# Performance work log

Measured on AMD Instinct MI355X. Metric: run time of the kernel, lower is better.

The kernel has to match this reference:

```python
import math
import jax, jax.numpy as jnp
from jax import lax
import numpy as np

D_MODEL = 1024
BATCH = 16
SEQ = 256
DEPTH = 2
DEC_BATCH = 8
DEC_SEQ = 2048
PAST_LEN = 256

GRID_W = 64
D_FF = 2816
N_MOD = 9
EPS = 1e-6
N_DIR = 2
CONV_W = 4
CHUNK = 64
SSM_HEADS = 8
SSM_HEAD_DIM = 64
SSM_INNER = SSM_HEADS * SSM_HEAD_DIM
SSM_GROUPS = 2
SSM_STATE = 64
SSM_CONV_DIM = SSM_INNER + 2 * SSM_GROUPS * SSM_STATE
ATTN_HEADS = 8
KV_HEADS = 2
HEAD_DIM = 64
ATTN_INNER = ATTN_HEADS * HEAD_DIM
ROPE_THETA = 10000.0
Q_BLOCK = 128
DN_HEADS = 8
DN_HEAD_DIM = 64
DN_INNER = DN_HEADS * DN_HEAD_DIM
LRU_BLOCKS = 8
LRU_BLOCK_DIM = 64
LRU_WIDTH = LRU_BLOCKS * LRU_BLOCK_DIM
LRU_C = 8.0
N_BRANCH = 4
BRANCH_W = 512
IN_SIZES = (SSM_INNER, SSM_CONV_DIM, N_DIR * SSM_HEADS,
            ATTN_INNER, KV_HEADS * HEAD_DIM, KV_HEADS * HEAD_DIM,
            DN_INNER, DN_INNER, DN_INNER, N_DIR * DN_HEADS, N_DIR * DN_HEADS, DN_INNER,
            LRU_WIDTH, LRU_WIDTH,
            N_BRANCH * D_MODEL)
N_IN = sum(IN_SIZES)


def _rms_norm(x, g):
    xf = x.astype(jnp.float32)
    y = xf * lax.rsqrt(jnp.mean(xf * xf, axis=-1, keepdims=True) + EPS)
    return (y * g.astype(jnp.float32)).astype(x.dtype)


def _l2_norm(x):
    xf = x.astype(jnp.float32)
    return xf * lax.rsqrt(jnp.sum(xf * xf, axis=-1, keepdims=True) + EPS)


def _rev(z):
    return jnp.flip(z, axis=1)


def _adaln(cvec, w, b):
    return (jax.nn.silu(cvec) @ w + b).reshape(cvec.shape[0], N_MOD, D_MODEL)


def _swiglu(x, w13, w2):
    g, u = jnp.split(x @ w13, 2, axis=-1)
    return (jax.nn.silu(g) * u) @ w2


def _depthwise_conv(x, w, b):
    t = x.shape[1]
    lp = CONV_W // 2
    xp = jnp.pad(x, ((0, 0), (lp, CONV_W - 1 - lp), (0, 0)))
    out = b
    for j in range(CONV_W):
        out = out + w[j] * xp[:, j:j + t]
    return out


def _axial_rope(rows):
    n_freq = HEAD_DIM // 4
    inv = ROPE_THETA ** (-jnp.arange(n_freq, dtype=jnp.float32) / n_freq)
    row = jnp.repeat(jnp.arange(rows, dtype=jnp.float32), GRID_W)
    col = jnp.tile(jnp.arange(GRID_W, dtype=jnp.float32), rows)
    ang = jnp.stack([row[:, None] * inv, col[:, None] * inv], axis=1)
    return jnp.cos(ang), jnp.sin(ang)


def _apply_rope(x, cos, sin):
    b, t, h, d = x.shape
    xr = x.astype(jnp.float32).reshape(b, t, h, 2, 2, d // 4)
    x1, x2 = xr[..., 0, :], xr[..., 1, :]
    c = cos[None, :, None]
    s = sin[None, :, None]
    y = jnp.stack([x1 * c - x2 * s, x1 * s + x2 * c], axis=-2)
    return y.reshape(b, t, h, d).astype(x.dtype)


def _block_attention(q, k, v):
    b, t, h, d = q.shape
    g = h // KV_HEADS
    nb = t // Q_BLOCK
    qb = jnp.moveaxis(q.astype(jnp.float32).reshape(b, nb, Q_BLOCK, KV_HEADS, g, d), 1, 0)
    kf = k.astype(jnp.float32)
    vf = v.astype(jnp.float32)
    scale = d ** -0.5

    def attend(qblk):
        s = jnp.einsum('bqkgd,bskd->bkgqs', qblk, kf) * scale
        pr = jax.nn.softmax(s, axis=-1)
        return jnp.einsum('bkgqs,bskd->bqkgd', pr, vf)

    o = lax.map(attend, qb)
    return jnp.moveaxis(o, 0, 1).reshape(b, t, h, d)


def _ssd_scan(x, dt, a, bm, cm, h0):
    bsz, t, nh, hp = x.shape
    ns = bm.shape[-1]
    nc = t // CHUNK
    xc = x.astype(jnp.float32).reshape(bsz, nc, CHUNK, nh, hp)
    dtc = dt.astype(jnp.float32).reshape(bsz, nc, CHUNK, nh)
    bc = bm.astype(jnp.float32).reshape(bsz, nc, CHUNK, nh, ns)
    cc = cm.astype(jnp.float32).reshape(bsz, nc, CHUNK, nh, ns)
    acum = jnp.cumsum(dtc * a.astype(jnp.float32), axis=2)
    mask = jnp.tril(jnp.ones((CHUNK, CHUNK), dtype=bool))[None, None, :, :, None]
    seg = acum[:, :, :, None, :] - acum[:, :, None, :, :]
    decay = jnp.exp(jnp.where(mask, seg, -jnp.inf))
    scores = jnp.einsum('bcihn,bcjhn->bcijh', cc, bc) * decay * dtc[:, :, None, :, :]
    y_intra = jnp.einsum('bcijh,bcjhp->bcihp', scores, xc)
    w_end = jnp.exp(acum[:, :, -1:, :] - acum) * dtc
    chunk_states = jnp.einsum('bcjh,bcjhn,bcjhp->bchpn', w_end, bc, xc)
    chunk_decay = jnp.exp(acum[:, :, -1, :])

    def step(h, inp):
        s, d = inp
        return d[:, :, None, None] * h + s, h

    h_last, h_prev = lax.scan(step, h0.astype(jnp.float32),
                              (jnp.moveaxis(chunk_states, 1, 0), jnp.moveaxis(chunk_decay, 1, 0)))
    h_prev = jnp.moveaxis(h_prev, 0, 1)
    y_inter = jnp.einsum('bcihn,bchpn->bcihp', cc, h_prev) * jnp.exp(acum)[..., None]
    return (y_intra + y_inter).reshape(bsz, t, nh, hp), h_last


def _delta_scan(q, k, v, g, beta, s0):
    bsz, t, nh, dk = q.shape
    dv = v.shape[-1]
    nc = t // CHUNK

    def chunks(z):
        z = jnp.moveaxis(z.astype(jnp.float32), 2, 1)
        return z.reshape(bsz, nh, nc, CHUNK, *z.shape[3:])

    q = chunks(q) * dk ** -0.5
    k = chunks(k)
    v = chunks(v)
    g = chunks(g)
    beta = chunks(beta)
    gc = jnp.cumsum(g, axis=-1)
    incl = jnp.tril(jnp.ones((CHUNK, CHUNK), dtype=bool))
    strict = jnp.tril(jnp.ones((CHUNK, CHUNK), dtype=bool), k=-1)
    decay = jnp.exp(jnp.where(incl, gc[..., :, None] - gc[..., None, :], -jnp.inf))
    kb = k * beta[..., None]
    m = jnp.where(strict, jnp.einsum('bhcik,bhcjk->bhcij', kb, k) * decay, 0.0)
    eye = jnp.eye(CHUNK, dtype=jnp.float32)
    rhs = jnp.concatenate([v * beta[..., None], kb * jnp.exp(gc)[..., None]], axis=-1)
    sol = lax.linalg.triangular_solve(m + eye, rhs, left_side=True, lower=True, unit_diagonal=True)
    u, w = sol[..., :dv], sol[..., dv:]
    qk = jnp.where(incl, jnp.einsum('bhcik,bhcjk->bhcij', q, k) * decay, 0.0)
    qg = q * jnp.exp(gc)[..., None]
    kdec = k * jnp.exp(gc[..., -1:] - gc)[..., None]
    gl = jnp.exp(gc[..., -1])

    def step(s, inp):
        u_c, w_c, qk_c, qg_c, kd_c, gl_c = inp
        v_new = u_c - jnp.einsum('bhik,bhkv->bhiv', w_c, s)
        o = jnp.einsum('bhik,bhkv->bhiv', qg_c, s) + jnp.einsum('bhij,bhjv->bhiv', qk_c, v_new)
        s = s * gl_c[..., None, None] + jnp.einsum('bhjk,bhjv->bhkv', kd_c, v_new)
        return s, o

    xs = (jnp.moveaxis(u, 2, 0), jnp.moveaxis(w, 2, 0), jnp.moveaxis(qk, 2, 0),
          jnp.moveaxis(qg, 2, 0), jnp.moveaxis(kdec, 2, 0), jnp.moveaxis(gl, 2, 0))
    s_last, o = lax.scan(step, s0.astype(jnp.float32), xs)
    o = jnp.moveaxis(o, 0, 2).reshape(bsz, nh, t, dv)
    return jnp.moveaxis(o, 1, 2), s_last


def _linear_scan(a, b, h0):
    def comb(l, r):
        return (l[0] * r[0], r[0] * l[1] + r[1])

    acum, bcum = lax.associative_scan(comb, (a, b), axis=1)
    h = acum * h0.astype(jnp.float32)[:, None] + bcum
    return h, h[:, -1]


def _token_mix(xn, p, rope, ctx):
    bsz, t, _ = xn.shape
    f32 = jnp.float32
    proj = xn @ p['w_in']
    splits = np.cumsum(IN_SIZES)[:-1]
    (z_a, xbc_a, dt_a, q_b, k_b, v_b, q_c, k_c, v_c, beta_c, a_c, gate_c,
     x_d, y_d, gate_raw) = jnp.split(proj, splits, axis=-1)
    if ctx is None:
        ssm_f = jnp.zeros((bsz, SSM_HEADS, SSM_HEAD_DIM, SSM_STATE), f32)
        ssm_b = ssm_f
        dn_f = jnp.zeros((bsz, DN_HEADS, DN_HEAD_DIM, DN_HEAD_DIM), f32)
        dn_b = dn_f
        lru_f = jnp.zeros((bsz, LRU_WIDTH), f32)
        lru_b = lru_f
    else:
        ck, cv, ssm_f, ssm_b, dn_f, dn_b, lru_f, lru_b = ctx

    xbc = jax.nn.silu(_depthwise_conv(xbc_a, p['ssm_conv_w'], p['ssm_conv_b']))
    rep = SSM_HEADS // SSM_GROUPS
    xs = xbc[..., :SSM_INNER].reshape(bsz, t, SSM_HEADS, SSM_HEAD_DIM)
    gn = SSM_GROUPS * SSM_STATE
    bm = jnp.repeat(xbc[..., SSM_INNER:SSM_INNER + gn].reshape(bsz, t, SSM_GROUPS, SSM_STATE), rep, axis=2)
    cm = jnp.repeat(xbc[..., SSM_INNER + gn:].reshape(bsz, t, SSM_GROUPS, SSM_STATE), rep, axis=2)
    dt = jax.nn.softplus(dt_a.reshape(bsz, t, N_DIR, SSM_HEADS).astype(f32) + p['ssm_dt_bias'])
    a_ssm = -jnp.exp(p['ssm_a_log'].astype(f32))
    y_f, ssm_f_new = _ssd_scan(xs, dt[:, :, 0], a_ssm[0], bm, cm, ssm_f)
    y_bk, ssm_b_new = _ssd_scan(_rev(xs), _rev(dt[:, :, 1]), a_ssm[1], _rev(bm), _rev(cm), ssm_b)
    y = y_f + _rev(y_bk) + p['ssm_d'].astype(f32)[:, None] * xs
    o_a = _rms_norm(y.reshape(bsz, t, SSM_INNER) * jax.nn.silu(z_a.astype(f32)), p['ssm_norm'])

    q = _rms_norm(q_b.reshape(bsz, t, ATTN_HEADS, HEAD_DIM), p['attn_q_norm'])
    k = _rms_norm(k_b.reshape(bsz, t, KV_HEADS, HEAD_DIM), p['attn_k_norm'])
    v = v_b.reshape(bsz, t, KV_HEADS, HEAD_DIM)
    if ctx is None:
        o_b = _block_attention(q, k, v)
    else:
        cos, sin = rope
        q = _apply_rope(q, cos, sin)
        k_lat = _apply_rope(k, cos, sin)
# ... rest of the reference not shown
```

## Files before the change

### kernel.hip

```cpp
#include <hip/hip_runtime.h>
#include <hip/hip_bf16.h>
#include <hip/hip_cooperative_groups.h>
#include <cstdio>
namespace cg = cooperative_groups;

typedef __attribute__((ext_vector_type(8))) short bf16x8;
typedef __attribute__((ext_vector_type(4))) float f32x4;
typedef unsigned short bfu;

constexpr int NTOK = 20480, NCTX = 4096, DM = 1024, DFF = 2816, NINP = 9264, NPROJ = 5168, LDP = 5376;
#ifndef REP_GEMM
#define REP_GEMM 1
#endif
#ifndef REP_SCAN
#define REP_SCAN 1
#endif
constexpr int NTHREADS = 512;
constexpr int LDS_BYTES = 131072;
constexpr int C_Z = 0, C_XBC = 512, C_DT = 1280, C_QB = 1296, C_KB = 1808, C_VB = 1936, C_QC = 2064,
              C_BETA = 3600, C_AC = 3616, C_GC = 3632, C_XD = 4144, C_YD = 4656;
constexpr int C_MRG = 2064;
constexpr size_t O_NK = 20971520, O_NV = 22020096, O_SSM = 23068672, O_DELTA = 25165824, O_LRU = 27262976;
constexpr size_t WS_W13A = 0;
constexpr size_t WS_W2A = WS_W13A + (size_t)5632 * 1024 * 2;
// ... 320 lines not shown
      for (int i = 0; i < MI; i++) ra0[i] = *(const u32x4*)(ap + (size_t)i * 64 * lda + ko_);
#pragma unroll
      for (int i = 0; i < 2; i++) rb0[i] = *(const u32x4*)(bp + (size_t)i * 64 * ldb + ko_);
    }
  {
      const int ko_ = (1) << 6;
#pragma unroll
      for (int i = 0; i < MI; i++) ra1[i] = *(const u32x4*)(ap + (size_t)i * 64 * lda + ko_);
#pragma unroll
      for (int i = 0; i < 2; i++) rb1[i] = *(const u32x4*)(bp + (size_t)i * 64 * ldb + ko_);
    }
  {
#pragma unroll
      for (int i = 0; i < MI; i++) *(u32x4*)(lds + st_off + i * 64 * 128) = ra0[i];
#pragma unroll
      for (int i = 0; i < 2; i++) *(u32x4*)(lds + BM * 128 + st_off + i * 64 * 128) = rb0[i];
    }
  __syncthreads();
#pragma unroll 1
  for (int kt = 0; kt < nk; kt += 2) {
    {
      const int ko_ = ((kt + 2 < nk) ? kt + 2 : kt) << 6;
#pragma unroll
      for (int i = 0; i < MI; i++) ra0[i] = *(const u32x4*)(ap + (size_t)i * 64 * lda + ko_);
#pragma unroll
      for (int i = 0; i < 2; i++) rb0[i] = *(const u32x4*)(bp + (size_t)i * 64 * ldb + ko_);
    }
    gemm_compute<MI>(lds, fa_off, fb_off, lq, sw, acc);
    {
#pragma unroll
      for (int i = 0; i < MI; i++) *(u32x4*)((lds + STAGE) + st_off + i * 64 * 128) = ra1[i];
#pragma unroll
      for (int i = 0; i < 2; i++) *(u32x4*)((lds + STAGE) + BM * 128 + st_off + i * 64 * 128) = rb1[i];
    }
    __syncthreads();
    {
      const int ko_ = ((kt + 3 < nk) ? kt + 3 : kt) << 6;
#pragma unroll
      for (int i = 0; i < MI; i++) ra1[i] = *(const u32x4*)(ap + (size_t)i * 64 * lda + ko_);
#pragma unroll
      for (int i = 0; i < 2; i++) rb1[i] = *(const u32x4*)(bp + (size_t)i * 64 * ldb + ko_);
    }
    gemm_compute<MI>(lds + STAGE, fa_off, fb_off, lq, sw, acc);
    if (kt + 2 < nk) {
#pragma unroll
      for (int i = 0; i < MI; i++) *(u32x4*)(lds + st_off + i * 64 * 128) = ra0[i];
#pragma unroll
      for (int i = 0; i < 2; i++) *(u32x4*)(lds + BM * 128 + st_off + i * 64 * 128) = rb0[i];
    }
    __syncthreads();
  }
}

template <int MI>
__device__ __forceinline__ void gemm_main_ring(const bfu* __restrict__ A, int lda, const bfu* __restrict__ Bt, int ldb,
                                          int K, f32x4 (&acc)[MI][4], char* lds) {
  constexpr int BM = 64 * MI;
  constexpr int STAGE = (BM + 128) * 128;
  const int tid = tid_(), lane = tid & 63, w = tid >> 6, wm = w >> 1, wn = w & 1;
  const int lrow = tid >> 3, lch = tid & 7;
  const bfu* ap = A + (size_t)lrow * lda + lch * 8;
  const bfu* bp = Bt + (size_t)lrow * ldb + lch * 8;
  const int st_off = lrow * 128 + ((lch ^ ((lrow >> 1) & 7)) << 4);
  const int sw = (lane & 15) >> 1, lq = lane >> 4;
  const int fa_off = (wm * 16 * MI + (lane & 15)) * 128;
  const int fb_off = BM * 128 + (wn * 64 + (lane & 15)) * 128;
  u32x4 ra0[MI], rb0[2], ra1[MI], rb1[2], ra2[MI], rb2[2], ra3[MI], rb3[2];
  const int nk = K >> 6;
#define GL(RA, RB, T)                                                                                         \
  {                                                                                                           \
    const int ko_ = (((T) < nk) ? (T) : 0) << 6;                                                              \
    _Pragma("unroll") for (int i = 0; i < MI; i++) RA[i] = *(const u32x4*)(ap + (size_t)i * 64 * lda + ko_);  \
    _Pragma("unroll") for (int i = 0; i < 2; i++) RB[i] = *(const u32x4*)(bp + (size_t)i * 64 * ldb + ko_);   \
  }
#define GS(RA, RB, SB)                                                                                        \
  {                                                                                                           \
    _Pragma("unroll") for (int i = 0; i < MI; i++) *(u32x4*)((SB) + st_off + i * 64 * 128) = RA[i];           \
    _Pragma("unroll") for (int i = 0; i < 2; i++) *(u32x4*)((SB) + BM * 128 + st_off + i * 64 * 128) = RB[i]; \
  }
  __syncthreads();
  GL(ra0, rb0, 0);
  GL(ra1, rb1, 1);
  GL(ra2, rb2, 2);
  GS(ra0, rb0, lds);
  __syncthreads();
#pragma unroll 1
  for (int kt = 0; kt < nk; kt += 4) {
    GL(ra3, rb3, kt + 3);
    gemm_compute<MI>(lds, fa_off, fb_off, lq, sw, acc);
    GS(ra1, rb1, lds + STAGE);
    __syncthreads();
    GL(ra0, rb0, kt + 4);
    gemm_compute<MI>(lds + STAGE, fa_off, fb_off, lq, sw, acc);
    GS(ra2, rb2, lds);
    __syncthreads();
    GL(ra1, rb1, kt + 5);
    gemm_compute<MI>(lds, fa_off, fb_off, lq, sw, acc);
    GS(ra3, rb3, lds + STAGE);
    __syncthreads();
    GL(ra2, rb2, kt + 6);
    gemm_compute<MI>(lds + STAGE, fa_off, fb_off, lq, sw, acc);
    if (kt + 4 < nk) GS(ra0, rb0, lds);
    __syncthreads();
  }
#undef GL
#undef GS
}

__device__ __forceinline__ void gemm2_compute(const char* sb, int fa_off, int fb_off, int lq, int sw, f32x4 (&acc)[4][8]) {
#pragma unroll
  for (int ks = 0; ks < 2; ks++) {
    const int ch = ((ks * 4 + lq) ^ sw) << 4;
    bf16x8 af[4], bfr[8];
#pragma unroll
    for (int mi = 0; mi < 4; mi++) af[mi] = *(const bf16x8*)(sb + fa_off + mi * 16 * 128 + ch);
#pragma unroll
    for (int ni = 0; ni < 8; ni++) bfr[ni] = *(const bf16x8*)(sb + fb_off + ni * 16 * 128 + ch);
#pragma unroll
    for (int mi = 0; mi < 4; mi++)
#pragma unroll
      for (int ni = 0; ni < 8; ni++)
        acc[mi][ni] = __builtin_amdgcn_mfma_f32_16x16x32_bf16(bfr[ni], af[mi], acc[mi][ni], 0, 0, 0);
  }
}
__device__ __forceinline__ void gemm_main2(const bfu* __restrict__ A, int lda, const bfu* __restrict__ Bt, int ldb, int K,
                                           f32x4 (&acc)[4][8], char* lds) {
  constexpr int STAGE = 512 * 128;
  const int tid = tid_(), lane = tid & 63, w = tid >> 6, wm = w >> 1, wn = w & 1;
  const int lrow = tid >> 3, lch = tid & 7;
  const bfu* ap = A + (size_t)lrow * lda + lch * 8;
  const bfu* bp = Bt + (size_t)lrow * ldb + lch * 8;
  const int st_off = lrow * 128 + ((lch ^ ((lrow >> 1) & 7)) << 4);
  const int sw = (lane & 15) >> 1, lq = lane >> 4;
  const int fa_off = (wm * 64 + (lane & 15)) * 128;
  const int fb_off = 256 * 128 + (wn * 128 + (lane & 15)) * 128;
  u32x4 ra0[4], rb0[4], ra1[4], rb1[4];
  const int nk = K >> 6;
  __syncthreads();
#pragma unroll
  for (int i = 0; i < 4; i++) ra0[i] = *(const u32x4*)(ap + (size_t)i * 64 * lda);
#pragma unroll
  for (int i = 0; i < 4; i++) rb0[i] = *(const u32x4*)(bp + (size_t)i * 64 * ldb);
#pragma unroll
  for (int i = 0; i < 4; i++) ra1[i] = *(const u32x4*)(ap + (size_t)i * 64 * lda + 64);
#pragma unroll
  for (int i = 0; i < 4; i++) rb1[i] = *(const u32x4*)(bp + (size_t)i * 64 * ldb + 64);
#pragma unroll
  for (int i = 0; i < 4; i++) *(u32x4*)(lds + st_off + i * 64 * 128) = ra0[i];
#pragma unroll
  for (int i = 0; i < 4; i++) *(u32x4*)(lds + 256 * 128 + st_off + i * 64 * 128) = rb0[i];
  __syncthreads();
#pragma unroll 1
  for (int kt = 0; kt < nk; kt += 2) {
    {
      const int ko = ((kt + 2 < nk) ? kt + 2 : kt) << 6;
#pragma unroll
      for (int i = 0; i < 4; i++) ra0[i] = *(const u32x4*)(ap + (size_t)i * 64 * lda + ko);
#pragma unroll
      for (int i = 0; i < 4; i++) rb0[i] = *(const u32x4*)(bp + (size_t)i * 64 * ldb + ko);
    }
    gemm2_compute(lds, fa_off, fb_off, lq, sw, acc);
// ... 122 lines not shown
}

__device__ __forceinline__ void phase_gemm_win(const Params& p, char* lds) {
  const bfu* A = ws_bf(p, WS_XN);
  const bfu* W = ws_bf(p, WS_WIN);
  bfu* proj = ws_bf(p, WS_PROJ);
  float* ctrl = (float*)(p.ws + WS_CTRL);
  const int lane = tid_() & 63, w = tid_() >> 6, wm = w >> 1, wn = w & 1;
  const int nM = NTOK / 256, nN = LDP / 256;
  for (int t = blockIdx.x; t < nM * nN; t += gridDim.x) {
    int tm, tn;
    remap_tile(t, nM, nN, tm, tn);
    f32x4 acc[4][8];
#pragma unroll
    for (int mi = 0; mi < 4; mi++)
#pragma unroll
      for (int ni = 0; ni < 8; ni++) acc[mi][ni] = f32x4{0.f, 0.f, 0.f, 0.f};
    gemm_main2(A + (size_t)tm * 256 * 1024, 1024, W + (size_t)tn * 256 * 1024, 1024, 1024, acc, lds);
#pragma unroll
    for (int ni = 0; ni < 8; ni++) {
      const int cb = tn * 256 + wn * 128 + ni * 16;
      const int col = cb + (lane >> 4) * 4;
      int cc = -1;
      if (cb == C_DT) cc = (lane >> 4) * 4;
      else if (cb == C_BETA) cc = 16 + (lane >> 4) * 4;
      else if (cb == C_AC) cc = 32 + (lane >> 4) * 4;
#pragma unroll
      for (int mi = 0; mi < 4; mi++) {
        const int row = tm * 256 + wm * 64 + mi * 16 + (lane & 15);
        uint2 pk; pk.x = pack2(acc[mi][ni][0], acc[mi][ni][1]); pk.y = pack2(acc[mi][ni][2], acc[mi][ni][3]);
        *(uint2*)(proj + (size_t)row * LDP + col) = pk;
        if (cc >= 0) *(float4*)(ctrl + (size_t)row * 48 + cc) = make_float4(acc[mi][ni][0], acc[mi][ni][1], acc[mi][ni][2], acc[mi][ni][3]);
      }
    }
  }
}

__device__ __forceinline__ void phase_gemm_merge(const Params& p, char* lds) {
  const bfu* XN = ws_bf(p, WS_XN);
  const bfu* WG = ws_bf(p, WS_WG);
  const bfu* WB = ws_bf(p, WS_WBR);
  bfu* proj = ws_bf(p, WS_PROJ);
  const int lane = tid_() & 63, w = tid_() >> 6, wm = w >> 1, wn = w & 1;
  const int nM = NTOK / 128, nN = 8;
  for (int t = blockIdx.x; t < nM * nN; t += gridDim.x) {
    int tm, tn;
    remap_tile(t, nM, nN, tm, tn);
    f32x4 mrg[2][4];
    zero_acc<2>(mrg);
#pragma unroll 1
    for (int n = 0; n < 4; n++) {
      f32x4 g[2][4], a[2][4];
      zero_acc<2>(g);
      gemm_main_ring<2>(XN + (size_t)tm * 128 * 1024, 1024, WG + (size_t)(n * 1024 + tn * 128) * 1024, 1024, 1024, g, lds);
      zero_acc<2>(a);
      gemm_main_ring<2>(proj + (size_t)tm * 128 * LDP + (n == 0 ? C_Z : n == 1 ? C_QB : n == 2 ? C_GC : C_YD), LDP, WB + (size_t)(n * 1024 + tn * 128) * 512, 512, 512, a, lds);
#pragma unroll
      for (int mi = 0; mi < 2; mi++)
#pragma unroll
        for (int ni = 0; ni < 4; ni++)
#pragma unroll
          for (int j = 0; j < 4; j++) mrg[mi][ni][j] += sigmoidf_(g[mi][ni][j]) * a[mi][ni][j];
    }
#pragma unroll
    for (int mi = 0; mi < 2; mi++)
#pragma unroll
      for (int ni = 0; ni < 4; ni++) {
        const int row = tm * 128 + wm * 32 + mi * 16 + (lane & 15);
        const int col = tn * 128 + wn * 64 + ni * 16 + (lane >> 4) * 4;
        uint2 pk; pk.x = pack2(mrg[mi][ni][0], mrg[mi][ni][1]); pk.y = pack2(mrg[mi][ni][2], mrg[mi][ni][3]);
        *(uint2*)(proj + (size_t)row * LDP + C_MRG + col) = pk;
      }
  }
}

__device__ __forceinline__ void phase_prep(const Params& p, int l) {
  const int lane = tid_() & 63, w = tid_() >> 6;
  bfu* proj = ws_bf(p, WS_PROJ);
  const float gq = p.in[I_QN][l * 64 + lane], gk = p.in[I_KN][l * 64 + lane];
  const float* rc = (const float*)(p.ws + WS_ROPE);
  const float* rs = rc + 1024;
  for (int row = blockIdx.x * 8 + w; row < NTOK; row += gridDim.x * 8) {
    const bool lat = row >= NCTX;
    const int t = lat ? ((row - NCTX) & 2047) : (row & 255);
    float cs = 1.f, sn = 0.f;
    if (lat) {
      int pos = (lane < 32) ? (t >> 6) : (t & 63);
      cs = rc[pos * 16 + (lane & 15)];
      sn = rs[pos * 16 + (lane & 15)];
    }
    const bool hi = (lane >> 4) & 1;
    for (int hv = 0; hv < 10; hv++) {
      bfu* ptr = proj + (size_t)row * LDP + (hv < 8 ? C_QB + hv * 64 : C_KB + (hv - 8) * 64) + lane;
      float x = bf2f(*ptr);
      float ss = wave_sum(x * x);
      float y = x * rsqrtf(ss * (1.f / 64.f) + 1e-6f) * (hv < 8 ? gq : gk);
      float o = y;
      if (lat) {
        float pr = __shfl_xor(y, 16, 64);
        o = hi ? (pr * sn + y * cs) : (y * cs - pr * sn);
      }
      *ptr = f2bf(o);
      if (!lat && hv >= 8) {
        int b = row >> 8;
        size_t idx = ((((size_t)b * 2 + l) * 256 + t) * 2 + (hv - 8)) * 64 + lane;
        p.out[O_NK + idx] = y;
        p.out[O_NV + idx] = bf2f(proj[(size_t)row * LDP + C_VB + (hv - 8) * 64 + lane]);
      }
    }
  }
}

__device__ __forceinline__ void conv8(const bfu* proj, int row0, int T, int tt, int col, const float* cw, int cwld,
                                      int cidx, const float* cb, float* o) {
  float4 b0 = *(const float4*)(cb + cidx), b1 = *(const float4*)(cb + cidx + 4);
  o[0] = b0.x; o[1] = b0.y; o[2] = b0.z; o[3] = b0.w; o[4] = b1.x; o[5] = b1.y; o[6] = b1.z; o[7] = b1.w;
#pragma unroll
  for (int j = 0; j < 4; j++) {
    int t2 = tt + j - 2;
    if (t2 >= 0 && t2 < T) {
      uint4 xv = *(const uint4*)(proj + (size_t)(row0 + t2) * LDP + col);
      float x[8];
      unpack8(xv, x);
      float4 w0 = *(const float4*)(cw + j * cwld + cidx), w1 = *(const float4*)(cw + j * cwld + cidx + 4);
      o[0] += w0.x * x[0]; o[1] += w0.y * x[1]; o[2] += w0.z * x[2]; o[3] += w0.w * x[3];
      o[4] += w1.x * x[4]; o[5] += w1.y * x[5]; o[6] += w1.z * x[6]; o[7] += w1.w * x[7];
    }
  }
}

__device__ __forceinline__ void scan_out(const float* ol, bfu* bufy, int row0, int ts, int dir, int t8, int colbase,
                                         bool second) {
  const int s = t8 >> 3, dc = t8 & 7;
  const int tt = dir ? ts + 31 - s : ts + s;
  float f[8];
  float4 a = *(const float4*)(ol + s * 64 + dc * 8), b = *(const float4*)(ol + s * 64 + dc * 8 + 4);
  f[0] = a.x; f[1] = a.y; f[2] = a.z; f[3] = a.w; f[4] = b.x; f[5] = b.y; f[6] = b.z; f[7] = b.w;
  bfu* dst = bufy + (size_t)(row0 + tt) * 512 + colbase + dc * 8;
  if (second) {
    float e[8];
    unpack8(*(const uint4*)dst, e);
#pragma unroll
    for (int i = 0; i < 8; i++) f[i] += e[i];
  }
  *(uint4*)dst = pack8(f);
}

typedef float f32x2 __attribute__((ext_vector_type(2)));
__device__ __forceinline__ float quad_sum(float v) {
  v += __int_as_float(__builtin_amdgcn_update_dpp(0, __float_as_int(v), 0xB1, 0xF, 0xF, true));
  v += __int_as_float(__builtin_amdgcn_update_dpp(0, __float_as_int(v), 0x4E, 0xF, 0xF, true));
  return v;
}
__device__ __forceinline__ float oct_sum(float v) {
  v = quad_sum(v);
  v = DPP_ADD(v, 0x141);
  return v;
}
__device__ __forceinline__ void load_taps(const bfu* proj, int row0, int T, int tt, int col, uint4 (&raw)[4]) {
#pragma unroll
  for (int j = 0; j < 4; j++) {
    int t2 = tt + j - 2;
    raw[j] = (t2 >= 0 && t2 < T) ? *(const uint4*)(proj + (size_t)(row0 + t2) * LDP + col) : make_uint4(0, 0, 0, 0);
  }
}
__device__ __forceinline__ void conv_lds(const uint4 (&raw)[4], const float* cwl, int dc, float* o) {
  {
    float4 b0 = *(const float4*)(cwl + 4 * 64 + dc * 8), b1 = *(const float4*)(cwl + 4 * 64 + dc * 8 + 4);
    o[0] = b0.x; o[1] = b0.y; o[2] = b0.z; o[3] = b0.w; o[4] = b1.x; o[5] = b1.y; o[6] = b1.z; o[7] = b1.w;
  }
#pragma unroll
  for (int j = 0; j < 4; j++) {
    float x[8];
    unpack8(raw[j], x);
    float4 w0 = *(const float4*)(cwl + j * 64 + dc * 8), w1 = *(const float4*)(cwl + j * 64 + dc * 8 + 4);
    o[0] += w0.x * x[0]; o[1] += w0.y * x[1]; o[2] += w0.z * x[2]; o[3] += w0.w * x[3];
    o[4] += w1.x * x[4]; o[5] += w1.y * x[5]; o[6] += w1.z * x[6]; o[7] += w1.w * x[7];
  }
}
__device__ __forceinline__ void ld16(const float* src, f32x2 (&d)[8]) {
#pragma unroll
  for (int i = 0; i < 4; i++) {
    float4 a = *(const float4*)(src + i * 4);
    d[2 * i] = f32x2{a.x, a.y};
    d[2 * i + 1] = f32x2{a.z, a.w};
  }
}

typedef __attribute__((ext_vector_type(16))) float f32x16;
#define MFMA32(a, b, c) __builtin_amdgcn_mfma_f32_32x32x16_bf16((a), (b), (c), 0, 0, 0)
__device__ __forceinline__ int crow32(int r, int hi) { return (r & 3) + 8 * (r >> 2) + 4 * hi; }
__device__ __forceinline__ void st16bf(bfu* dst, const f32x2 (&S)[8]) {
  float f[16];
#pragma unroll
  for (int i = 0; i < 8; i++) { f[2 * i] = S[i].x; f[2 * i + 1] = S[i].y; }
  *(uint4*)dst = pack8(f);
  *(uint4*)(dst + 8) = pack8(f + 8);
}
// ... 12 lines not shown
  const int b = lat ? seq - 16 : seq, T = lat ? 2048 : 256, row0 = lat ? NCTX + b * 2048 : b * 256;
  char* dbase = lds + dir * 59776;
  float* vl = (float*)dbase;
  float* Ml = (float*)(dbase + 8192);
  bfu* kdT = (bfu*)(dbase + 12800);
  float* ol = (float*)(dbase + 17920);
  bfu* qb = (bfu*)(dbase + 26112), *kb = (bfu*)(dbase + 30720), *s0t = (bfu*)(dbase + 35328), *vnt = (bfu*)(dbase + 44544),
      *qkb = (bfu*)(dbase + 49664);
  float* bl = (float*)(dbase + 52224), *egc = bl + 32, *gcm = bl + 64, *wl = bl + 96;
  float* cwl = (float*)(dbase + 52736);
  const bfu* proj = ws_bf(p, WS_PROJ);
  const float* ctrl = (const float*)(p.ws + WS_CTRL);
  bfu* bufy = ws_bf(p, WS_BUFY) + (size_t)1 * NTOK * 512;
  const int s_ld = t8 >> 3, dc = t8 & 7;
  const int wv = t8 >> 6, lane = t8 & 63, m32 = lane & 31, hi = lane >> 5;
  const int kt = wv >> 1, vt = wv & 1;
  __syncthreads();
  {
    const float* cw = p.in[I_DCW] + (size_t)l * 4 * 1536;
    const float* cb = p.in[I_DCB] + (size_t)l * 1536;
    for (int i = t8; i < 960; i += 256) {
      int m = i / 320, j = (i % 320) >> 6, d = i & 63;
      cwl[i] = (j < 4) ? cw[j * 1536 + m * 512 + h * 64 + d] : cb[m * 512 + h * 64 + d];
    }
  }
  f32x16 Sacc;
  if (lat) {
    const float* s0 = p.in[I_SDELTA] + ((((size_t)b * 2 + l) * 2 + dir) * 8 + h) * 4096;
#pragma unroll
    for (int r = 0; r < 16; r++) Sacc[r] = s0[(kt * 32 + crow32(r, hi)) * 64 + vt * 32 + m32];
  } else {
#pragma unroll
    for (int r = 0; r < 16; r++) Sacc[r] = 0.f;
  }
  const float neg_a = -__expf(p.in[I_DALOG][(l * 2 + dir) * 8 + h]);
  const float dtb = p.in[I_DDTB][(l * 2 + dir) * 8 + h];
  const int nc = T >> 5;
  uint4 raw[3][4];
  float c_a = 0.f, c_b = 0.f;
  {
    const int ts = (dir ? nc - 1 : 0) << 5;
    const int tt = dir ? ts + 31 - s_ld : ts + s_ld;
#pragma unroll
    for (int m = 0; m < 3; m++) load_taps(proj, row0, T, tt, C_QC + m * 512 + h * 64 + dc * 8, raw[m]);
    if (t8 < 32) {
      const int tt2 = dir ? ts + 31 - t8 : ts + t8;
      const float* cr = ctrl + (size_t)(row0 + tt2) * 48;
      c_a = cr[32 + dir * 8 + h]; c_b = cr[16 + dir * 8 + h];
    }
  }
  __syncthreads();
  for (int c = 0; c < nc; c++) {
    const int ts = (dir ? nc - 1 - c : c) << 5;
#pragma unroll
    for (int g4 = 0; g4 < 4; g4++) {
      uint2 pk;
      pk.x = pack2(Sacc[4 * g4], Sacc[4 * g4 + 1]);
      pk.y = pack2(Sacc[4 * g4 + 2], Sacc[4 * g4 + 3]);
      *(uint2*)(s0t + (vt * 32 + m32) * 72 + kt * 32 + 8 * g4 + 4 * hi) = pk;
    }
    if (t8 < 32) {
      const float g = neg_a * softplusf_(c_a + dtb);
      const float gc = prefix32(g, t8);
      const float gc_end = __shfl(gc, 31, 64);
      bl[t8] = sigmoidf_(c_b);
      gcm[t8] = gc;
      egc[t8] = __expf(gc);
      wl[t8] = __expf(gc_end - gc);
    }
    __syncthreads();
    {
      const float wsc = wl[s_ld];
      float oq[8], ok[8], ov[8];
      conv_lds(raw[0], cwl, dc, oq);
      conv_lds(raw[1], cwl + 320, dc, ok);
      conv_lds(raw[2], cwl + 640, dc, ov);
      float sq = 0.f, sk = 0.f;
#pragma unroll
      for (int i = 0; i < 8; i++) {
        oq[i] = siluf_(oq[i]); ok[i] = siluf_(ok[i]); ov[i] = siluf_(ov[i]);
        sq += oq[i] * oq[i]; sk += ok[i] * ok[i];
      }
      sq = oct_sum(sq); sk = oct_sum(sk);
      const float rq = rsqrtf(sq + 1e-6f) * 0.125f, rk = rsqrtf(sk + 1e-6f);
#pragma unroll
      for (int i = 0; i < 8; i++) { oq[i] *= rq; ok[i] *= rk; }
      *(uint4*)(qb + s_ld * 72 + dc * 8) = pack8(oq);
      *(uint4*)(kb + s_ld * 72 + dc * 8) = pack8(ok);
#pragma unroll
      for (int i = 0; i < 8; i += 2) {
        const unsigned pw = pack2(ok[i] * wsc, ok[i + 1] * wsc);
        kdT[(dc * 8 + i) * 40 + s_ld] = (bfu)(pw & 0xffff);
        kdT[(dc * 8 + i + 1) * 40 + s_ld] = (bfu)(pw >> 16);
      }
      *(float4*)(vl + s_ld * 64 + dc * 8) = make_float4(ov[0], ov[1], ov[2], ov[3]);
      *(float4*)(vl + s_ld * 64 + dc * 8 + 4) = make_float4(ov[4], ov[5], ov[6], ov[7]);
    }
    __syncthreads();
    {
      f32x16 acc;
#pragma unroll
      for (int r = 0; r < 16; r++) acc[r] = 0.f;
      const bfu* bsrc = (wv < 2) ? (s0t + (wv * 32 + m32) * 72) : (kb + m32 * 72);
      const bfu* asrc = (wv == 3) ? (qb + m32 * 72) : (kb + m32 * 72);
#pragma unroll
      for (int kk = 0; kk < 4; kk++) {
// ... 45 lines not shown
#pragma unroll
        for (int j = 0; j < i; j++) a -= Ml[(16 + i) * 36 + 16 + j] * x[j];
        x[i] = a;
      }
#pragma unroll
      for (int i = 0; i < 16; i += 2) *(unsigned*)(vnt + lane * 40 + 16 + i) = pack2(x[i], x[i + 1]);
    }
    __syncthreads();
    if (c + 1 < nc) {
      const int ts2 = (dir ? nc - 2 - c : c + 1) << 5;
      const int tt = dir ? ts2 + 31 - s_ld : ts2 + s_ld;
#pragma unroll
      for (int m = 0; m < 3; m++) load_taps(proj, row0, T, tt, C_QC + m * 512 + h * 64 + dc * 8, raw[m]);
      if (t8 < 32) {
        const int tt2 = dir ? ts2 + 31 - t8 : ts2 + t8;
        const float* cr = ctrl + (size_t)(row0 + tt2) * 48;
        c_a = cr[32 + dir * 8 + h]; c_b = cr[16 + dir * 8 + h];
      }
    }
    {
      const float dtot = egc[31];
#pragma unroll
      for (int r = 0; r < 16; r++) Sacc[r] *= dtot;
#pragma unroll
      for (int jj = 0; jj < 2; jj++) {
        const bf16x8 a = *(const bf16x8*)(kdT + (kt * 32 + m32) * 40 + jj * 16 + hi * 8);
        const bf16x8 bb = *(const bf16x8*)(vnt + (vt * 32 + m32) * 40 + jj * 16 + hi * 8);
        Sacc = MFMA32(a, bb, Sacc);
      }
    }
    if (wv < 2) {
      const int v0 = wv * 32;
      f32x16 acc;
#pragma unroll
      for (int r = 0; r < 16; r++) acc[r] = 0.f;
#pragma unroll
      for (int kk = 0; kk < 4; kk++) {
        const bf16x8 a = *(const bf16x8*)(qb + m32 * 72 + kk * 16 + hi * 8);
        const bf16x8 bb = *(const bf16x8*)(s0t + (v0 + m32) * 72 + kk * 16 + hi * 8);
        acc = MFMA32(a, bb, acc);
      }
#pragma unroll
      for (int r = 0; r < 16; r++) acc[r] *= egc[crow32(r, hi)];
#pragma unroll
      for (int jj = 0; jj < 2; jj++) {
        const bf16x8 a = *(const bf16x8*)(qkb + m32 * 40 + jj * 16 + hi * 8);
        const bf16x8 bb = *(const bf16x8*)(vnt + (v0 + m32) * 40 + jj * 16 + hi * 8);
        acc = MFMA32(a, bb, acc);
      }
#pragma unroll
      for (int r = 0; r < 16; r++) ol[crow32(r, hi) * 64 + v0 + m32] = acc[r];
    }
    __syncthreads();
    scan_out(ol, bufy, row0, ts, dir, t8, h * 64, c >= (nc >> 1));
    if (c == (nc >> 1) - 1) __threadfence();
  }
  if (!lat) {
    float* dst = p.out + O_DELTA + ((((size_t)b * 2 + l) * 2 + dir) * 8 + h) * 4096;
#pragma unroll
    for (int r = 0; r < 16; r++) dst[(kt * 32 + crow32(r, hi)) * 64 + vt * 32 + m32] = Sacc[r];
  }
}

__device__ __forceinline__ void ssd_unit(const Params& p, int l, int seq, int h, char* lds) {
  const int tid = tid_(), dir = tid >> 8, t8 = tid & 255;
  const bool lat = seq >= 16;
  const int b = lat ? seq - 16 : seq, T = lat ? 2048 : 256, row0 = lat ? NCTX + b * 2048 : b * 256;
  char* dbase = lds + dir * 59776;
  float* xl = (float*)dbase;
  bfu* xwT = (bfu*)(dbase + 8192), *bT = (bfu*)(dbase + 13312);
  float* ol = (float*)(dbase + 18432);
  bfu* cbf = (bfu*)(dbase + 26624), *bbf = (bfu*)(dbase + 31232), *h0b = (bfu*)(dbase + 35840), *xT = (bfu*)(dbase + 45056),
      *scb = (bfu*)(dbase + 50176);
  float* dtl = (float*)(dbase + 55296), *eal = dtl + 32, *acl = dtl + 64, *wl = dtl + 96;
  float* cwl = (float*)(dbase + 55936);
  const bfu* proj = ws_bf(p, WS_PROJ);
  const float* ctrl = (const float*)(p.ws + WS_CTRL);
  bfu* bufy = ws_bf(p, WS_BUFY);
  const int s_ld = t8 >> 3, dc = t8 & 7;
  const int wv = t8 >> 6, lane = t8 & 63, m32 = lane & 31, hi = lane >> 5;
  const int pt = wv >> 1, nt = wv & 1;
  const int grp = h >> 2;
  __syncthreads();
  {
    const float* cw = p.in[I_SCW] + (size_t)l * 4 * 768;
    const float* cb = p.in[I_SCB] + (size_t)l * 768;
    for (int i = t8; i < 960; i += 256) {
      int m = i / 320, j = (i % 320) >> 6, d = i & 63;
      int cidx = (m == 0) ? h * 64 + d : (m == 1 ? 512 + grp * 64 + d : 640 + grp * 64 + d);
      cwl[i] = (j < 4) ? cw[j * 768 + cidx] : cb[cidx];
    }
  }
  f32x16 Hacc;
  if (lat) {
    const float* s0 = p.in[I_SSSM] + ((((size_t)b * 2 + l) * 2 + dir) * 8 + h) * 4096;
#pragma unroll
    for (int r = 0; r < 16; r++) Hacc[r] = s0[(pt * 32 + crow32(r, hi)) * 64 + nt * 32 + m32];
  } else {
#pragma unroll
    for (int r = 0; r < 16; r++) Hacc[r] = 0.f;
  }
  const float a_ssm = -__expf(p.in[I_SALOG][(l * 2 + dir) * 8 + h]);
  const float dtb = p.in[I_SDTB][(l * 2 + dir) * 8 + h];
  const float Dh = (dir == 0) ? p.in[I_SD][l * 8 + h] : 0.f;
  const int nc = T >> 5;
  const int col0 = C_XBC + h * 64 + dc * 8, col1 = C_XBC + 512 + grp * 64 + dc * 8, col2 = C_XBC + 640 + grp * 64 + dc * 8;
  uint4 raw[3][4];
  float c_dt = 0.f;
  {
    const int ts = (dir ? nc - 1 : 0) << 5;
    const int tt = dir ? ts + 31 - s_ld : ts + s_ld;
    load_taps(proj, row0, T, tt, col0, raw[0]);
    load_taps(proj, row0, T, tt, col1, raw[1]);
    load_taps(proj, row0, T, tt, col2, raw[2]);
    if (t8 < 32) {
      const int tt2 = dir ? ts + 31 - t8 : ts + t8;
      c_dt = ctrl[(size_t)(row0 + tt2) * 48 + dir * 8 + h];
    }
  }
  __syncthreads();
  for (int c = 0; c < nc; c++) {
    const int ts = (dir ? nc - 1 - c : c) << 5;
#pragma unroll
    for (int r = 0; r < 16; r++) h0b[(pt * 32 + crow32(r, hi)) * 72 + nt * 32 + m32] = f2bf(Hacc[r]);
    if (t8 < 32) {
      const float dt = softplusf_(c_dt + dtb);
      const float la = dt * a_ssm;
      const float ac = prefix32(la, t8);
      const float ac_end = __shfl(ac, 31, 64);
      dtl[t8] = dt;
      acl[t8] = ac;
      eal[t8] = __expf(ac);
      wl[t8] = __expf(ac_end - ac) * dt;
    }
    __syncthreads();
    {
      const float wsc = wl[s_ld];
      float o[8];
      conv_lds(raw[0], cwl, dc, o);
#pragma unroll
      for (int i = 0; i < 8; i++) o[i] = siluf_(o[i]);
      *(float4*)(xl + s_ld * 64 + dc * 8) = make_float4(o[0], o[1], o[2], o[3]);
      *(float4*)(xl + s_ld * 64 + dc * 8 + 4) = make_float4(o[4], o[5], o[6], o[7]);
#pragma unroll
      for (int i = 0; i < 8; i += 2) {
        const unsigned pk = pack2(o[i], o[i + 1]), pw = pack2(o[i] * wsc, o[i + 1] * wsc);
        xT[(dc * 8 + i) * 40 + s_ld] = (bfu)(pk & 0xffff);
        xT[(dc * 8 + i + 1) * 40 + s_ld] = (bfu)(pk >> 16);
        xwT[(dc * 8 + i) * 40 + s_ld] = (bfu)(pw & 0xffff);
        xwT[(dc * 8 + i + 1) * 40 + s_ld] = (bfu)(pw >> 16);
      }
      conv_lds(raw[1], cwl + 320, dc, o);
#pragma unroll
      for (int i = 0; i < 8; i++) o[i] = siluf_(o[i]);
      {
        const uint4 pb = pack8(o);
        *(uint4*)(bbf + s_ld * 72 + dc * 8) = pb;
        bT[(dc * 8 + 0) * 40 + s_ld] = (bfu)(pb.x & 0xffff); bT[(dc * 8 + 1) * 40 + s_ld] = (bfu)(pb.x >> 16);
        bT[(dc * 8 + 2) * 40 + s_ld] = (bfu)(pb.y & 0xffff); bT[(dc * 8 + 3) * 40 + s_ld] = (bfu)(pb.y >> 16);
        bT[(dc * 8 + 4) * 40 + s_ld] = (bfu)(pb.z & 0xffff); bT[(dc * 8 + 5) * 40 + s_ld] = (bfu)(pb.z >> 16);
        bT[(dc * 8 + 6) * 40 + s_ld] = (bfu)(pb.w & 0xffff); bT[(dc * 8 + 7) * 40 + s_ld] = (bfu)(pb.w >> 16);
      }
      conv_lds(raw[2], cwl + 640, dc, o);
#pragma unroll
      for (int i = 0; i < 8; i++) o[i] = siluf_(o[i]);
      *(uint4*)(cbf + s_ld * 72 + dc * 8) = pack8(o);
    }
    __syncthreads();
    if (c + 1 < nc) {
      const int ts2 = (dir ? nc - 2 - c : c + 1) << 5;
      const int tt = dir ? ts2 + 31 - s_ld : ts2 + s_ld;
      load_taps(proj, row0, T, tt, col0, raw[0]);
      load_taps(proj, row0, T, tt, col1, raw[1]);
      load_taps(proj, row0, T, tt, col2, raw[2]);
      if (t8 < 32) {
// ... 8 lines not shown
#pragma unroll
      for (int jj = 0; jj < 2; jj++) {
        const bf16x8 a = *(const bf16x8*)(xwT + (pt * 32 + m32) * 40 + jj * 16 + hi * 8);
        const bf16x8 bb = *(const bf16x8*)(bT + (nt * 32 + m32) * 40 + jj * 16 + hi * 8);
        Hacc = MFMA32(a, bb, Hacc);
      }
    }
    bfu* mysc = scb + (wv & 1) * 1280;
    if (wv < 2) {
      f32x16 acc;
#pragma unroll
      for (int r = 0; r < 16; r++) acc[r] = 0.f;
#pragma unroll
      for (int kk = 0; kk < 4; kk++) {
        const bf16x8 a = *(const bf16x8*)(cbf + m32 * 72 + kk * 16 + hi * 8);
        const bf16x8 bb = *(const bf16x8*)(bbf + m32 * 72 + kk * 16 + hi * 8);
        acc = MFMA32(a, bb, acc);
      }
      const float aj = acl[m32], dj = dtl[m32];
#pragma unroll
      for (int r = 0; r < 16; r++) {
        const int i = crow32(r, hi);
        const float val = (m32 <= i) ? acc[r] * __expf(acl[i] - aj) * dj : 0.f;
        mysc[i * 40 + m32] = f2bf(val);
      }
    }
    __syncthreads();
    if (wv < 2) {
      const int p0 = wv * 32;
      f32x16 acc;
#pragma unroll
      for (int r = 0; r < 16; r++) acc[r] = 0.f;
#pragma unroll
      for (int kk = 0; kk < 4; kk++) {
        const bf16x8 a = *(const bf16x8*)(cbf + m32 * 72 + kk * 16 + hi * 8);
        const bf16x8 bb = *(const bf16x8*)(h0b + (p0 + m32) * 72 + kk * 16 + hi * 8);
        acc = MFMA32(a, bb, acc);
      }
#pragma unroll
      for (int r = 0; r < 16; r++) acc[r] *= eal[crow32(r, hi)];
#pragma unroll
      for (int jj = 0; jj < 2; jj++) {
        const bf16x8 a = *(const bf16x8*)(mysc + m32 * 40 + jj * 16 + hi * 8);
        const bf16x8 bb = *(const bf16x8*)(xT + (p0 + m32) * 40 + jj * 16 + hi * 8);
        acc = MFMA32(a, bb, acc);
      }
#pragma unroll
      for (int r = 0; r < 16; r++) {
        const int i = crow32(r, hi);
        ol[i * 64 + p0 + m32] = acc[r] + Dh * xl[i * 64 + p0 + m32];
      }
    }
    __syncthreads();
    scan_out(ol, bufy, row0, ts, dir, t8, h * 64, c >= (nc >> 1));
    if (c == (nc >> 1) - 1) __threadfence();
  }
  if (!lat) {
    float* dst = p.out + O_SSM + ((((size_t)b * 2 + l) * 2 + dir) * 8 + h) * 4096;
#pragma unroll
    for (int r = 0; r < 16; r++) dst[(pt * 32 + crow32(r, hi)) * 64 + nt * 32 + m32] = Hacc[r];
  }
}

__device__ __forceinline__ void lru_unit(const Params& p, int l, int seq, int k, char* lds) {
  const int tid = tid_(), dir = tid >> 8, t8 = tid & 255;
  const bool lat = seq >= 16;
  const int b = lat ? seq - 16 : seq, T = lat ? 2048 : 256, row0 = lat ? NCTX + b * 2048 : b * 256;
  char* dbase = lds + dir * 59776;
  bfu* wT = (bfu*)dbase;
  float* xl = (float*)(dbase + 18432);
  bfu* xb = (bfu*)(dbase + 26624);
  float* gl = (float*)(dbase + 31232);
  float* ol = (float*)(dbase + 47616);
  float* cA = (float*)(dbase + 55808), *cU = (float*)(dbase + 56832), *carry = (float*)(dbase + 57856);
  float* cwl = (float*)(dbase + 58112);
  const bfu* proj = ws_bf(p, WS_PROJ);
  bfu* bufy = ws_bf(p, WS_BUFY) + (size_t)2 * NTOK * 512;
  const int e = t8 & 63, tq = t8 >> 6;
  const int s_ld = t8 >> 3, dc = t8 & 7;
  const int wv = t8 >> 6, lane = t8 & 63, m32 = lane & 31, hi = lane >> 5;
  __syncthreads();
  {
    const float* wa = p.in[I_LWA] + (size_t)((l * 2 + dir) * 8 + k) * 4096;
    const float* wi = p.in[I_LWI] + (size_t)((l * 2 + dir) * 8 + k) * 4096;
    for (int i = t8; i < 4096; i += 256) {
      const int d = i >> 6, ee = i & 63;
      wT[ee * 72 + d] = f2bf(wa[i]);
      wT[(64 + ee) * 72 + d] = f2bf(wi[i]);
    }
    if (t8 < 64) carry[t8] = lat ? p.in[I_SLRU][(((size_t)b * 2 + l) * 2 + dir) * 512 + k * 64 + t8] : 0.f;
    const float* cw = p.in[I_LCW] + (size_t)l * 4 * 512;
    const float* cb = p.in[I_LCB] + (size_t)l * 512;
    for (int i = t8; i < 320; i += 256) {
      int j = i >> 6, d = i & 63;
      cwl[i] = (j < 4) ? cw[j * 512 + k * 64 + d] : cb[k * 64 + d];
    }
  }
  const int ecol = wv * 32 + m32;
  const float gbias = (ecol < 64) ? p.in[I_LBA][(l * 2 + dir) * 512 + k * 64 + ecol]
                                  : p.in[I_LBI][(l * 2 + dir) * 512 + k * 64 + (ecol - 64)];
  const float sp = softplusf_(-p.in[I_LLAM][(l * 2 + dir) * 512 + k * 64 + e]);
  const int nc = T >> 5;
  uint4 raw[4];
  {
    const int ts = (dir ? nc - 1 : 0) << 5;
    const int tt = dir ? ts + 31 - s_ld : ts + s_ld;
    load_taps(proj, row0, T, tt, C_XD + k * 64 + dc * 8, raw);
  }
  __syncthreads();
  for (int c = 0; c < nc; c++) {
    const int ts = (dir ? nc - 1 - c : c) << 5;
    {
      float o[8];
      conv_lds(raw, cwl, dc, o);
      float* dst = xl + s_ld * 64 + dc * 8;
      *(float4*)dst = make_float4(o[0], o[1], o[2], o[3]);
      *(float4*)(dst + 4) = make_float4(o[4], o[5], o[6], o[7]);
      *(uint4*)(xb + s_ld * 72 + dc * 8) = pack8(o);
    }
    __syncthreads();
    if (c + 1 < nc) {
      const int ts2 = (dir ? nc - 2 - c : c + 1) << 5;
      const int tt = dir ? ts2 + 31 - s_ld : ts2 + s_ld;
      load_taps(proj, row0, T, tt, C_XD + k * 64 + dc * 8, raw);
    }
    {
      f32x16 acc;
#pragma unroll
      for (int r = 0; r < 16; r++) acc[r] = 0.f;
#pragma unroll
      for (int kk = 0; kk < 4; kk++) {
        const bf16x8 a = *(const bf16x8*)(xb + m32 * 72 + kk * 16 + hi * 8);
        const bf16x8 bb = *(const bf16x8*)(wT + ecol * 72 + kk * 16 + hi * 8);
        acc = MFMA32(a, bb, acc);
      }
#pragma unroll
      for (int r = 0; r < 16; r++) gl[crow32(r, hi) * 128 + ecol] = sigmoidf_(acc[r] + gbias);
    }
    __syncthreads();
    float av[8], uv[8];
    float Ac = 1.f, Uc = 0.f;
#pragma unroll
    for (int i = 0; i < 8; i++) {
      const int s = tq * 8 + i;
      const float r = gl[s * 128 + e], ig = gl[s * 128 + 64 + e];
      float la = -8.f * r * sp;
      float a = __expf(la);
      float u = sqrtf(fmaxf(1.f - a * a, 0.f)) * ig * xl[s * 64 + e];
      av[i] = a; uv[i] = u;
      Uc = a * Uc + u;
      Ac *= a;
    }
    cA[tq * 64 + e] = Ac;
    cU[tq * 64 + e] = Uc;
    __syncthreads();
    float hh = carry[e];
    for (int q = 0; q < tq; q++) hh = cA[q * 64 + e] * hh + cU[q * 64 + e];
#pragma unroll
    for (int i = 0; i < 8; i++) {
      hh = av[i] * hh + uv[i];
      ol[(tq * 8 + i) * 64 + e] = hh;
    }
    __syncthreads();
    if (tq == 3) carry[e] = hh;
    scan_out(ol, bufy, row0, ts, dir, t8, k * 64, c >= (nc >> 1));
    if (c == (nc >> 1) - 1) __threadfence();
  }
  __syncthreads();
  if (!lat && t8 < 64) p.out[O_LRU + (((size_t)b * 2 + l) * 2 + dir) * 512 + k * 64 + t8] = carry[t8];
}


__device__ __forceinline__ void attn_tile(const char* Kl, const bfu* Vt, int lane, int lq, int sw, const bf16x8 (&qf)[2],
                                          f32x4 (&O)[4], float& m, float& lsum) {
    f32x4 sc[4];
#pragma unroll
    for (int st = 0; st < 4; st++) {
      sc[st] = f32x4{0.f, 0.f, 0.f, 0.f};
#pragma unroll
      for (int s = 0; s < 2; s++) {
        bf16x8 kf = *(const bf16x8*)(Kl + (st * 16 + (lane & 15)) * 128 + (((s * 4 + lq) ^ sw) << 4));
        sc[st] = __builtin_amdgcn_mfma_f32_16x16x32_bf16(kf, qf[s], sc[st], 0, 0, 0);
      }
    }
    float mx = -1e30f;
#pragma unroll
    for (int st = 0; st < 4; st++)
#pragma unroll
      for (int j = 0; j < 4; j++) { sc[st][j] *= 0.125f; mx = fmaxf(mx, sc[st][j]); }
    mx = fmaxf(mx, __shfl_xor(mx, 16, 64));
    mx = fmaxf(mx, __shfl_xor(mx, 32, 64));
    const float mn = fmaxf(m, mx);
    const float corr = __expf(m - mn);
    m = mn;
    lsum *= corr;
#pragma unroll
    for (int i = 0; i < 4; i++)
#pragma unroll
      for (int j = 0; j < 4; j++) O[i][j] *= corr;
    float ps = 0.f;
#pragma unroll
    for (int st = 0; st < 4; st++)
#pragma unroll
      for (int j = 0; j < 4; j++) { sc[st][j] = __expf(sc[st][j] - mn); ps += sc[st][j]; }
    lsum += ps;
#pragma unroll
    for (int s2 = 0; s2 < 2; s2++) {
      union { uint4 u; bf16x8 v; } pf;
      pf.u.x = pack2(sc[2 * s2][0], sc[2 * s2][1]); pf.u.y = pack2(sc[2 * s2][2], sc[2 * s2][3]);
      pf.u.z = pack2(sc[2 * s2 + 1][0], sc[2 * s2 + 1][1]); pf.u.w = pack2(sc[2 * s2 + 1][2], sc[2 * s2 + 1][3]);
#pragma unroll
      for (int ds = 0; ds < 4; ds++) {
        const bfu* vr = Vt + (ds * 16 + (lane & 15)) * 68;
        union { uint2 u2[2]; bf16x8 v; } vf;
        vf.u2[0] = *(const uint2*)(vr + (2 * s2) * 16 + lq * 4);
        vf.u2[1] = *(const uint2*)(vr + (2 * s2 + 1) * 16 + lq * 4);
        O[ds] = __builtin_amdgcn_mfma_f32_16x16x32_bf16(vf.v, pf.v, O[ds], 0, 0, 0);
      }
    }
// ... 352 lines not shown
```

Baseline: 5.520 ms.

## Prefetch opposite-direction scan output early; drop ring-buffered GEMM in merge phase

The three bidirectional scan units (DeltaNet, SSD, RG-LRU) now issue the global read of the other direction's partial output at the start of each chunk, so its latency overlaps the chunk's compute instead of stalling at the final write. A block barrier is added after the midpoint fence so both direction halves see each other's writes before the prefetches begin. The merge-phase GEMMs switch from the four-stage register ring variant back to the plain gemm_main pipeline, and the ring variant is deleted. The early read lengthens register live ranges, and the extra barrier adds one synchronisation per scan.

```diff
diff --git a/kernel.hip b/kernel.hip
--- a/kernel.hip
+++ b/kernel.hip
@@ -396,61 +396,6 @@
   }
 }
 
-template <int MI>
-__device__ __forceinline__ void gemm_main_ring(const bfu* __restrict__ A, int lda, const bfu* __restrict__ Bt, int ldb,
-                                          int K, f32x4 (&acc)[MI][4], char* lds) {
-  constexpr int BM = 64 * MI;
-  constexpr int STAGE = (BM + 128) * 128;
-  const int tid = tid_(), lane = tid & 63, w = tid >> 6, wm = w >> 1, wn = w & 1;
-  const int lrow = tid >> 3, lch = tid & 7;
-  const bfu* ap = A + (size_t)lrow * lda + lch * 8;
-  const bfu* bp = Bt + (size_t)lrow * ldb + lch * 8;
-  const int st_off = lrow * 128 + ((lch ^ ((lrow >> 1) & 7)) << 4);
-  const int sw = (lane & 15) >> 1, lq = lane >> 4;
-  const int fa_off = (wm * 16 * MI + (lane & 15)) * 128;
-  const int fb_off = BM * 128 + (wn * 64 + (lane & 15)) * 128;
-  u32x4 ra0[MI], rb0[2], ra1[MI], rb1[2], ra2[MI], rb2[2], ra3[MI], rb3[2];
-  const int nk = K >> 6;
-#define GL(RA, RB, T)                                                                                         \
-  {                                                                                                           \
-    const int ko_ = (((T) < nk) ? (T) : 0) << 6;                                                              \
-    _Pragma("unroll") for (int i = 0; i < MI; i++) RA[i] = *(const u32x4*)(ap + (size_t)i * 64 * lda + ko_);  \
-    _Pragma("unroll") for (int i = 0; i < 2; i++) RB[i] = *(const u32x4*)(bp + (size_t)i * 64 * ldb + ko_);   \
-  }
-#define GS(RA, RB, SB)                                                                                        \
-  {                                                                                                           \
-    _Pragma("unroll") for (int i = 0; i < MI; i++) *(u32x4*)((SB) + st_off + i * 64 * 128) = RA[i];           \
-    _Pragma("unroll") for (int i = 0; i < 2; i++) *(u32x4*)((SB) + BM * 128 + st_off + i * 64 * 128) = RB[i]; \
-  }
-  __syncthreads();
-  GL(ra0, rb0, 0);
-  GL(ra1, rb1, 1);
-  GL(ra2, rb2, 2);
-  GS(ra0, rb0, lds);
-  __syncthreads();
-#pragma unroll 1
-  for (int kt = 0; kt < nk; kt += 4) {
-    GL(ra3, rb3, kt + 3);
-    gemm_compute<MI>(lds, fa_off, fb_off, lq, sw, acc);
-    GS(ra1, rb1, lds + STAGE);
-    __syncthreads();
-    GL(ra0, rb0, kt + 4);
-    gemm_compute<MI>(lds + STAGE, fa_off, fb_off, lq, sw, acc);
-    GS(ra2, rb2, lds);
-    __syncthreads();
-    GL(ra1, rb1, kt + 5);
-    gemm_compute<MI>(lds, fa_off, fb_off, lq, sw, acc);
-    GS(ra3, rb3, lds + STAGE);
-    __syncthreads();
-    GL(ra2, rb2, kt + 6);
-    gemm_compute<MI>(lds + STAGE, fa_off, fb_off, lq, sw, acc);
-    if (kt + 4 < nk) GS(ra0, rb0, lds);
-    __syncthreads();
-  }
-#undef GL
-#undef GS
-}
-
 __device__ __forceinline__ void gemm2_compute(const char* sb, int fa_off, int fb_off, int lq, int sw, f32x4 (&acc)[4][8]) {
 #pragma unroll
   for (int ks = 0; ks < 2; ks++) {
@@ -679,9 +624,9 @@
     for (int n = 0; n < 4; n++) {
       f32x4 g[2][4], a[2][4];
       zero_acc<2>(g);
-      gemm_main_ring<2>(XN + (size_t)tm * 128 * 1024, 1024, WG + (size_t)(n * 1024 + tn * 128) * 1024, 1024, 1024, g, lds);
+      gemm_main<2>(XN + (size_t)tm * 128 * 1024, 1024, WG + (size_t)(n * 1024 + tn * 128) * 1024, 1024, 1024, g, lds);
       zero_acc<2>(a);
-      gemm_main_ring<2>(proj + (size_t)tm * 128 * LDP + (n == 0 ? C_Z : n == 1 ? C_QB : n == 2 ? C_GC : C_YD), LDP, WB + (size_t)(n * 1024 + tn * 128) * 512, 512, 512, a, lds);
+      gemm_main<2>(proj + (size_t)tm * 128 * LDP + (n == 0 ? C_Z : n == 1 ? C_QB : n == 2 ? C_GC : C_YD), LDP, WB + (size_t)(n * 1024 + tn * 128) * 512, 512, 512, a, lds);
 #pragma unroll
       for (int mi = 0; mi < 2; mi++)
 #pragma unroll
@@ -757,7 +702,7 @@
 }
 
 __device__ __forceinline__ void scan_out(const float* ol, bfu* bufy, int row0, int ts, int dir, int t8, int colbase,
-                                         bool second) {
+                                         bool second, const uint4& prev) {
   const int s = t8 >> 3, dc = t8 & 7;
   const int tt = dir ? ts + 31 - s : ts + s;
   float f[8];
@@ -766,11 +711,16 @@
   bfu* dst = bufy + (size_t)(row0 + tt) * 512 + colbase + dc * 8;
   if (second) {
     float e[8];
-    unpack8(*(const uint4*)dst, e);
+    unpack8(prev, e);
 #pragma unroll
     for (int i = 0; i < 8; i++) f[i] += e[i];
   }
   *(uint4*)dst = pack8(f);
+}
+__device__ __forceinline__ uint4 scan_prev(const bfu* bufy, int row0, int ts, int dir, int t8, int colbase, bool second) {
+  const int s = t8 >> 3, dc = t8 & 7;
+  const int tt = dir ? ts + 31 - s : ts + s;
+  return second ? *(const uint4*)(bufy + (size_t)(row0 + tt) * 512 + colbase + dc * 8) : make_uint4(0, 0, 0, 0);
 }
 
 typedef float f32x2 __attribute__((ext_vector_type(2)));
@@ -889,6 +839,7 @@
   __syncthreads();
   for (int c = 0; c < nc; c++) {
     const int ts = (dir ? nc - 1 - c : c) << 5;
+    const uint4 yprev = scan_prev(bufy, row0, ts, dir, t8, h * 64, c >= (nc >> 1));
 #pragma unroll
     for (int g4 = 0; g4 < 4; g4++) {
       uint2 pk;
@@ -1040,8 +991,8 @@
       for (int r = 0; r < 16; r++) ol[crow32(r, hi) * 64 + v0 + m32] = acc[r];
     }
     __syncthreads();
-    scan_out(ol, bufy, row0, ts, dir, t8, h * 64, c >= (nc >> 1));
-    if (c == (nc >> 1) - 1) __threadfence();
+    scan_out(ol, bufy, row0, ts, dir, t8, h * 64, c >= (nc >> 1), yprev);
+    if (c == (nc >> 1) - 1) { __threadfence(); __syncthreads(); }
   }
   if (!lat) {
     float* dst = p.out + O_DELTA + ((((size_t)b * 2 + l) * 2 + dir) * 8 + h) * 4096;
@@ -1109,6 +1060,7 @@
   __syncthreads();
   for (int c = 0; c < nc; c++) {
     const int ts = (dir ? nc - 1 - c : c) << 5;
+    const uint4 yprev = scan_prev(bufy, row0, ts, dir, t8, h * 64, c >= (nc >> 1));
 #pragma unroll
     for (int r = 0; r < 16; r++) h0b[(pt * 32 + crow32(r, hi)) * 72 + nt * 32 + m32] = f2bf(Hacc[r]);
     if (t8 < 32) {
@@ -1223,8 +1175,8 @@
       }
     }
     __syncthreads();
-    scan_out(ol, bufy, row0, ts, dir, t8, h * 64, c >= (nc >> 1));
-    if (c == (nc >> 1) - 1) __threadfence();
+    scan_out(ol, bufy, row0, ts, dir, t8, h * 64, c >= (nc >> 1), yprev);
+    if (c == (nc >> 1) - 1) { __threadfence(); __syncthreads(); }
   }
   if (!lat) {
     float* dst = p.out + O_SSM + ((((size_t)b * 2 + l) * 2 + dir) * 8 + h) * 4096;
@@ -1281,6 +1233,7 @@
   __syncthreads();
   for (int c = 0; c < nc; c++) {
     const int ts = (dir ? nc - 1 - c : c) << 5;
+    const uint4 yprev = scan_prev(bufy, row0, ts, dir, t8, k * 64, c >= (nc >> 1));
     {
       float o[8];
       conv_lds(raw, cwl, dc, o);
@@ -1334,8 +1287,8 @@
     }
     __syncthreads();
     if (tq == 3) carry[e] = hh;
-    scan_out(ol, bufy, row0, ts, dir, t8, k * 64, c >= (nc >> 1));
-    if (c == (nc >> 1) - 1) __threadfence();
+    scan_out(ol, bufy, row0, ts, dir, t8, k * 64, c >= (nc >> 1), yprev);
+    if (c == (nc >> 1) - 1) { __threadfence(); __syncthreads(); }
   }
   __syncthreads();
   if (!lat && t8 < 64) p.out[O_LRU + (((size_t)b * 2 + l) * 2 + dir) * 512 + k * 64 + t8] = carry[t8];
```

Result: no change. 5.426 ms (-1.7%).
